# Kernel optimization log

Hardware: AMD Instinct MI355X
Metric: run time of the kernel (lower is better)

Reference implementation:

```python
"""Hybrid decoder trunk: parallel head groups (Hymba-style) of a chunked gated-DeltaNet linear attention
and a causal multi-scale pooling mixer sharing one combined input projection and one output projection,
followed by a gated MLP with a causal depthwise convolution (ConvFFN), pre-RMSNorm, plain residual adds
and one final RMSNorm.

Inputs:  x (BATCH, SEQ, D_MODEL) float32, per-layer parameters stacked over a leading DEPTH axis.
Output:  (BATCH, SEQ, D_MODEL).
"""
import math
import jax, jax.numpy as jnp
from jax import lax

D_MODEL = 2048
BATCH = 4
SEQ = 2048
DEPTH = 1

MIX_WIDTH = D_MODEL
DN_WIDTH = MIX_WIDTH // 2
DN_HEAD_DIM = 128
DN_HEADS = DN_WIDTH // DN_HEAD_DIM
POOL_WIDTH = MIX_WIDTH - DN_WIDTH
POOL_WINDOWS = (2, 4, 8, 16)
POOL_GROUPS = len(POOL_WINDOWS)
POOL_GROUP_DIM = POOL_WIDTH // POOL_GROUPS
SHORT_CONV = 4
CHUNK = 64
D_FF = 5632
FFN_CONV = 3
EPS = 1e-6
IN_WIDTH = 4 * DN_WIDTH + 2 * DN_HEADS + POOL_WIDTH


def rms_norm(x, w):
    xf = x.astype(jnp.float32)
    y = xf * lax.rsqrt(jnp.mean(xf * xf, axis=-1, keepdims=True) + EPS)
    return (y * w.astype(jnp.float32)).astype(x.dtype)


def l2norm(x):
    return x * lax.rsqrt(jnp.sum(x * x, axis=-1, keepdims=True) + EPS)


def causal_dwconv(x, w, b=None):
    K = w.shape[0]
    S = x.shape[1]
    xp = jnp.pad(x, ((0, 0), (K - 1, 0), (0, 0)))
    y = w[0] * xp[:, :S]
    for j in range(1, K):
        y = y + w[j] * xp[:, j:j + S]
    if b is not None:
        y = y + b
    return y


def chunk_gated_delta_rule(q, k, v, beta, g):
    """Gated delta rule S_t = exp(g_t)(I - b_t k_t k_t^T) S_{t-1} + b_t k_t v_t^T, o_t = S_t^T q_t.
    q,k (B,H,S,dk) l2-normalised, v (B,H,S,dv), beta,g (B,H,S); all float32. Returns (B,H,S,dv)."""
    B, H, S, dk = q.shape
    dv = v.shape[-1]
    n = S // CHUNK
    q = q * (dk ** -0.5)
    rs = lambda t: t.reshape(B, H, n, CHUNK, *t.shape[3:])
    q, k, v, beta, g = rs(q), rs(k), rs(v), rs(beta), rs(g)
    g = jnp.cumsum(g, axis=-1)
    k_beta = k * beta[..., None]
    v_beta = v * beta[..., None]
    idx = jnp.arange(CHUNK)
    causal = idx[:, None] >= idx[None, :]
    strict = idx[:, None] > idx[None, :]
    decay = jnp.exp(jnp.where(causal, g[..., :, None] - g[..., None, :], -jnp.inf))
    L = jnp.where(strict, jnp.einsum('bhncd,bhnmd->bhncm', k_beta, k) * decay, 0.0)
    eye = jnp.eye(CHUNK, dtype=q.dtype)
    rhs = jnp.concatenate([v_beta, k_beta * jnp.exp(g)[..., None]], axis=-1)
    sol = lax.linalg.triangular_solve(L + eye, rhs, left_side=True, lower=True, unit_diagonal=True)
    value, k_cum = sol[..., :dv], sol[..., dv:]
    qk = jnp.einsum('bhncd,bhnmd->bhncm', q, k) * decay
    q_g = q * jnp.exp(g)[..., None]
    k_tail = k * jnp.exp(g[..., -1:] - g)[..., None]
    g_last = jnp.exp(g[..., -1])
    xs = tuple(jnp.moveaxis(t, 2, 0) for t in (qk, q_g, k_tail, value, k_cum, g_last))

    def step(state, inp):
        qk_c, qg_c, kt_c, v_c, kc_c, gl_c = inp
        v_new = v_c - jnp.einsum('bhcd,bhde->bhce', kc_c, state)
        o = jnp.einsum('bhcd,bhde->bhce', qg_c, state) + jnp.einsum('bhcm,bhme->bhce', qk_c, v_new)
        state = state * gl_c[..., None, None] + jnp.einsum('bhcd,bhce->bhde', kt_c, v_new)
        return state, o

    state0 = jnp.zeros((B, H, dk, dv), dtype=q.dtype)
    _, o = lax.scan(step, state0, xs)
    return jnp.moveaxis(o, 0, 2).reshape(B, H, S, dv)


def multiscale_pool(u, pool_w, pool_scale):
    """Causal PoolFormer token mixer: per channel group, trailing-window mean (window 2/4/8/16,
    cumulative-sum form, count excludes padding) minus the token, per-group linear map, per-channel scale."""
    B, S, _ = u.shape
    uf = u.astype(jnp.float32).reshape(B, S, POOL_GROUPS, POOL_GROUP_DIM)
    csum = jnp.cumsum(uf, axis=1)
    pos = jnp.arange(1, S + 1, dtype=jnp.float32)[None, :, None]
    pooled = []
    for gi, w in enumerate(POOL_WINDOWS):
        c = csum[:, :, gi]
        prev = jnp.pad(c, ((0, 0), (w, 0), (0, 0)))[:, :S]
        pooled.append((c - prev) / jnp.minimum(pos, float(w)) - uf[:, :, gi])
    d = jnp.stack(pooled, axis=2)
    y = jnp.einsum('bsgc,gcd->bsgd', d, pool_w.astype(jnp.float32)).reshape(B, S, POOL_WIDTH)
    return (y * pool_scale.astype(jnp.float32)).astype(u.dtype)


def hybrid_layer(x, norm1_w, w_in, conv_qkv_w, a_log, dt_bias, out_norm_w, pool_w, pool_scale,
                 w_out, norm2_w, w_up, conv_ffn_w, conv_ffn_b, w_down):
    B, S, _ = x.shape
    f32 = jnp.float32
    h = rms_norm(x, norm1_w)
    proj = h @ w_in
    cuts = [3 * DN_WIDTH, 4 * DN_WIDTH, 4 * DN_WIDTH + DN_HEADS, 4 * DN_WIDTH + 2 * DN_HEADS]
    qkv, z, beta_logit, a_logit, u = jnp.split(proj, cuts, axis=-1)
    qkv = jax.nn.silu(causal_dwconv(qkv, conv_qkv_w))
    q, k, v = jnp.split(qkv, 3, axis=-1)
    to_heads = lambda t: t.reshape(B, S, DN_HEADS, DN_HEAD_DIM).transpose(0, 2, 1, 3).astype(f32)
    q = l2norm(to_heads(q))
    k = l2norm(to_heads(k))
    v = to_heads(v)
    beta = jax.nn.sigmoid(beta_logit.astype(f32)).transpose(0, 2, 1)
    g = (-jnp.exp(a_log.astype(f32)) *
         jax.nn.softplus(a_logit.astype(f32) + dt_bias.astype(f32))).transpose(0, 2, 1)
    o = chunk_gated_delta_rule(q, k, v, beta, g).transpose(0, 2, 1, 3)
    o = rms_norm(o, out_norm_w) * jax.nn.silu(z.reshape(B, S, DN_HEADS, DN_HEAD_DIM).astype(f32))
    o_dn = o.reshape(B, S, DN_WIDTH).astype(x.dtype)
    o_pool = multiscale_pool(u, pool_w, pool_scale)
    x = x + jnp.concatenate([o_dn, o_pool], axis=-1) @ w_out
    h = rms_norm(x, norm2_w)
    up = causal_dwconv(h @ w_up, conv_ffn_w, conv_ffn_b)
    gate, val = jnp.split(up, 2, axis=-1)
    x = x + (jax.nn.silu(gate) * val) @ w_down
    return x


def setup_inputs(seed: int = 0) -> dict:
    key = jax.random.key(seed)
    ks = jax.random.split(key, 17)
    nrm = lambda k, shape, s: jax.random.normal(k, shape, dtype=jnp.float32) * s
    L = DEPTH
    dt = jnp.exp(jax.random.uniform(ks[5], (L, DN_HEADS), minval=math.log(1e-3), maxval=math.log(0.1)))
    return {
        "x": nrm(ks[0], (BATCH, SEQ, D_MODEL), 1.0),
        "norm1_w": 1.0 + nrm(ks[1], (L, D_MODEL), 0.02),
        "w_in": nrm(ks[2], (L, D_MODEL, IN_WIDTH), D_MODEL ** -0.5),
        "conv_qkv_w": nrm(ks[3], (L, SHORT_CONV, 3 * DN_WIDTH), SHORT_CONV ** -0.5),
        "a_log": jnp.log(jax.random.uniform(ks[4], (L, DN_HEADS), minval=1.0, maxval=16.0)),
        "dt_bias": dt + jnp.log(-jnp.expm1(-dt)),
        "out_norm_w": 1.0 + nrm(ks[6], (L, DN_HEAD_DIM), 0.02),
        "pool_w": nrm(ks[7], (L, POOL_GROUPS, POOL_GROUP_DIM, POOL_GROUP_DIM), POOL_GROUP_DIM ** -0.5),
        "pool_scale": 1.0 + nrm(ks[8], (L, POOL_WIDTH), 0.02),
        "w_out": nrm(ks[9], (L, MIX_WIDTH, D_MODEL), MIX_WIDTH ** -0.5),
        "norm2_w": 1.0 + nrm(ks[10], (L, D_MODEL), 0.02),
        "w_up": nrm(ks[11], (L, D_MODEL, 2 * D_FF), D_MODEL ** -0.5),
        "conv_ffn_w": nrm(ks[12], (L, FFN_CONV, 2 * D_FF), FFN_CONV ** -0.5),
        "conv_ffn_b": nrm(ks[13], (L, 2 * D_FF), 0.01),
        "w_down": nrm(ks[14], (L, D_FF, D_MODEL), D_FF ** -0.5),
        "final_norm_w": 1.0 + nrm(ks[15], (D_MODEL,), 0.02),
    }


def reference(x, norm1_w, w_in, conv_qkv_w, a_log, dt_bias, out_norm_w, pool_w, pool_scale,
              w_out, norm2_w, w_up, conv_ffn_w, conv_ffn_b, w_down, final_norm_w):
    for l in range(DEPTH):
        x = hybrid_layer(x, norm1_w[l], w_in[l], conv_qkv_w[l], a_log[l], dt_bias[l], out_norm_w[l],
                         pool_w[l], pool_scale[l], w_out[l], norm2_w[l], w_up[l], conv_ffn_w[l],
                         conv_ffn_b[l], w_down[l])
    return rms_norm(x, final_norm_w)
```

## Files before the change

kernel.hip:

```cpp
#include <hip/hip_runtime.h>
#include <hip/hip_cooperative_groups.h>
#include <cstdio>
#include <cstdint>
namespace cg = cooperative_groups;

#ifndef ONE_LAUNCH
#define ONE_LAUNCH 1
#endif

#ifndef PLIST
#define PLIST 0,1,2,3,4,5,6,7,8
#endif
#define LAS __attribute__((address_space(3)))
typedef unsigned short bf16_t;
typedef short bf16x8 __attribute__((ext_vector_type(8)));
typedef float f32x4 __attribute__((ext_vector_type(4)));
typedef float f32x2 __attribute__((ext_vector_type(2)));
typedef float f32x16 __attribute__((ext_vector_type(16)));
typedef unsigned u32x4 __attribute__((ext_vector_type(4)));
typedef unsigned u32x2 __attribute__((ext_vector_type(2)));
typedef __bf16 bf16x2_t __attribute__((ext_vector_type(2)));

__device__ __forceinline__ unsigned pk2(float lo, float hi) { f32x2 v = {lo, hi}; bf16x2_t r = __builtin_convertvector(v, bf16x2_t); return __builtin_bit_cast(unsigned, r); }
__device__ __forceinline__ float bflo(unsigned w) { return __uint_as_float(w << 16); }
__device__ __forceinline__ float bfhi(unsigned w) { return __uint_as_float(w & 0xffff0000u); }
__device__ __forceinline__ float silu_f(float x) { return x / (1.0f + __expf(-x)); }

constexpr int SEQ = 2048, DM = 2048, MTOK = 8192;
constexpr int NH = 8, HD = 128, CH = 64, NCH = SEQ / CH;
constexpr int DFF = 5632, NUP = 2 * DFF;
constexpr int INW = 5136, NPROJ = 5120, N1 = 5376;
constexpr float EPS = 1e-6f;

constexpr size_t OFF_WIN = 0;
constexpr size_t OFF_WOUT = OFF_WIN + (size_t)N1 * DM * 2;
constexpr size_t OFF_WUP = OFF_WOUT + (size_t)DM * DM * 2;
constexpr size_t OFF_XB = OFF_WUP + (size_t)NUP * DM * 2;
constexpr size_t OFF_ACT = 0;
constexpr size_t OFF_WDOWN = OFF_XB + (size_t)MTOK * DM * 2;
constexpr size_t OFF_POOLT = OFF_WDOWN + (size_t)DM * DFF * 2;
constexpr size_t OFF_LOGIT = OFF_POOLT + 4 * 256 * 256 * 2;
constexpr size_t OFF_RSTD1 = OFF_LOGIT + (size_t)MTOK * 16 * 4;
constexpr size_t OFF_SSQ2 = OFF_RSTD1 + MTOK * 4;
constexpr size_t OFF_SSQ3 = OFF_SSQ2 + MTOK * 4;
constexpr size_t OFF_GLAST = OFF_SSQ3 + MTOK * 4;
constexpr size_t OFF_BAR = OFF_GLAST + 4096;
constexpr size_t OFF_B = ((OFF_BAR + 16384 + 1048575) / 1048576) * 1048576;
constexpr size_t OFF_UP = OFF_B;
constexpr size_t OFF_PROJ = OFF_B;
constexpr size_t CHUNK_BYTES = 32768 + 16384 * 3 + 8192;
constexpr size_t OFF_CHUNK = OFF_PROJ + (size_t)MTOK * NPROJ * 2;
constexpr size_t OFF_DPOOL = OFF_CHUNK + 1024 * CHUNK_BYTES;
constexpr size_t OFF_MIX = OFF_DPOOL + (size_t)MTOK * 1024 * 2;
constexpr size_t WS_END = OFF_MIX + (size_t)MTOK * DM * 2;
static_assert(OFF_ACT + (size_t)MTOK * DFF * 2 <= OFF_WDOWN, "act overlay");
static_assert(OFF_UP + (size_t)MTOK * NUP * 2 <= WS_END, "up overlay");

constexpr int LDS_BYTES = 147456, LDS_MISC = 147200;
static_assert(WS_END <= 369098752, "workspace budget");


#define XB_TMO      128
#define XB_XCNT(j)  (256  + 64 * (j))
#define XB_XSUB(j)  (1280 + 64 * (j))
#define XB_XGEN(j)  (2304 + 64 * (j))
#define XB_TOP      3328
#define XB_TOPGEN   3392
#define XCD_BAR_WORDS 3456
#define XB_SPIN_CAP (1u << 18)
__device__ __forceinline__ unsigned xb_ld(unsigned* p)              { return __hip_atomic_load(p, __ATOMIC_RELAXED, __HIP_MEMORY_SCOPE_AGENT); }
__device__ __forceinline__ unsigned xb_add(unsigned* p, unsigned v) { return __hip_atomic_fetch_add(p, v, __ATOMIC_RELAXED, __HIP_MEMORY_SCOPE_AGENT); }
__device__ __forceinline__ unsigned xb_xcc_id() { return (unsigned)__builtin_amdgcn_s_getreg((3 << 11) | 20) & 0xFu; }
#define XB_SPIN(cond, bar) do { unsigned _sp = 0; while (cond) { __builtin_amdgcn_s_sleep(1); \
    if ((++_sp & 255u) == 0u) { if (xb_ld(&(bar)[XB_TMO])) break; if (_sp > XB_SPIN_CAP) { atomicAdd(&(bar)[XB_TMO], 1u); break; } } } } while (0)
struct XcdBarrier { unsigned* bar; unsigned x; volatile LAS unsigned* st; };
__device__ __forceinline__ XcdBarrier xcd_barrier_post(unsigned* bar, volatile LAS unsigned* st) {
    XcdBarrier b; b.bar = bar; b.x = xb_xcc_id(); b.st = st;
    if (threadIdx.x == 0) (void)xb_add(&bar[XB_XCNT(b.x)], 1u);
    return b;
}
__device__ __forceinline__ void xcd_barrier_complete(unsigned* bar, unsigned x, unsigned& nloc, unsigned& nx) {
    const unsigned G = gridDim.x * gridDim.y * gridDim.z;
    unsigned sum, cnt, mine, sp = 0u;
// ... 270 lines not shown
        const f32x4* xr = (const f32x4*)(p.in[I_X] + (size_t)m * DM) + lane; f32x4 v[8]; float s = 0.f;
#pragma unroll
        for (int j = 0; j < 8; ++j) { v[j] = xr[64 * j]; s += (v[j][0] * v[j][0] + v[j][1] * v[j][1]) + (v[j][2] * v[j][2] + v[j][3] * v[j][3]); }
        s = wave_sum(s);
        if (lane == 0) rstd1[m] = rsqrtf(s * (1.0f / DM) + EPS);
        u32x2* o = (u32x2*)(XB + (size_t)m * DM) + lane;
#pragma unroll
        for (int j = 0; j < 8; ++j) { u32x2 w; w.x = pk2(v[j][0], v[j][1]); w.y = pk2(v[j][2], v[j][3]); o[64 * j] = w; }
    }
}


__device__ __forceinline__ void phase_prep2(const Params& p, LAS unsigned char* lds, int vw, int nvw) {
    const int lane = threadIdx.x & 63, wave = threadIdx.x >> 6;
    LAS float* scr = (LAS float*)(lds + wave * 16640);
    bf16_t* WupT = (bf16_t*)(p.ws + OFF_WUP); bf16_t* WdownT = (bf16_t*)(p.ws + OFF_WDOWN);
    constexpr int I_U = 32 * 176, I_D = 88 * 32;
    for (int it = vw; it < I_U + I_D; it += nvw) {
        if (it < I_U) { const int kb = it / 176, nb = it % 176; tr64_item(p.in[I_WUP], NUP, 64 * nb, WupT, DM, 64 * nb, 64 * kb, p.in[I_N2W], nullptr, scr, lane); }
        else { const int r = it - I_U, kb = r / 32, nb = r % 32; tr64_item(p.in[I_WDOWN], DM, 64 * nb, WdownT, DFF, 64 * nb, 64 * kb, nullptr, nullptr, scr, lane); }
    }
}

constexpr int CP_K = 0, CP_V = 33792, CP_L = 67584, CP_QB = 84992, CP_KH = 102400, CP_KL = 119808, CP_MISC = 137216;
__device__ __forceinline__ bf16x8 ld_b128(const LAS unsigned char* p) { return *(const LAS bf16x8*)p; }
__device__ __forceinline__ void chunk_prep(const Params& p, LAS unsigned char* lds, int item) {
    const int tid = threadIdx.x, lane = tid & 63, wave = __builtin_amdgcn_readfirstlane(tid >> 6);
    const int b = item >> 8, h = (item >> 5) & 7, n = item & 31;
    const int t0 = b * SEQ + n * CH, tl0 = n * CH;
    unsigned char* ws = p.ws;
    const bf16_t* proj = (const bf16_t*)(ws + OFF_PROJ);
    const float* logits = (const float*)(ws + OFF_LOGIT);
    unsigned char* cb = ws + OFF_CHUNK + (size_t)item * CHUNK_BYTES;
    float* value_o = (float*)cb; bf16_t* kcum_o = (bf16_t*)(cb + 32768); bf16_t* qg_o = (bf16_t*)(cb + 49152); bf16_t* ktT_o = (bf16_t*)(cb + 65536); bf16_t* qk_o = (bf16_t*)(cb + 81920);
    LAS float* kS = (LAS float*)(lds + CP_K); LAS float* vS = (LAS float*)(lds + CP_V); LAS float* Ls = (LAS float*)(lds + CP_L);
    LAS float* betaS = (LAS float*)(lds + CP_MISC); LAS float* gcS = betaS + 64; LAS float* sclk = betaS + 128; LAS float* egS = betaS + 192; LAS float* etS = betaS + 256;
    const float* cw = p.in[I_CONVQ];
    if (wave == 7) {
        const float lb = logits[(size_t)(t0 + lane) * 16 + h], la = logits[(size_t)(t0 + lane) * 16 + 8 + h];
        const float beta = 1.0f / (1.0f + __expf(-lb));
        const float x = la + p.in[I_DTB][h];
        const float sp = fmaxf(x, 0.f) + log1pf(__expf(-fabsf(x)));
        float g = -__expf(p.in[I_ALOG][h]) * sp;
#pragma unroll
        for (int o = 1; o < 64; o <<= 1) { const float t = __shfl_up(g, o); if (lane >= o) g += t; }
        const float gl = __shfl(g, 63);
        const float eg = __expf(g);
        betaS[lane] = beta; gcS[lane] = g; sclk[lane] = beta * eg; egS[lane] = eg; etS[lane] = __expf(gl - g);
        if (lane == 63) ((float*)(ws + OFF_GLAST))[item] = eg;
    }
#pragma unroll
    for (int kk = 0; kk < 6; ++kk) {
        const int it = tid + 512 * kk;
        const int mat = kk >> 1, r = (it & 1023) >> 4, c = (it & 15) * 8;
        const int col = mat * 1024 + h * HD + c;
        float a[8];
#pragma unroll
        for (int e = 0; e < 8; ++e) a[e] = 0.f;
#pragma unroll
        for (int j = 0; j < 4; ++j) {
            const int dt = r - 3 + j; const bool ok = (tl0 + dt >= 0);
            const u32x4 raw = *(const u32x4*)(proj + (size_t)(t0 + (ok ? dt : 0)) * NPROJ + col);
            const float msk = ok ? 1.0f : 0.0f;
            const f32x4 w0 = *(const f32x4*)(cw + j * 3072 + col) * msk, w1 = *(const f32x4*)(cw + j * 3072 + col + 4) * msk;
            a[0] += w0[0] * bflo(raw.x); a[1] += w0[1] * bfhi(raw.x); a[2] += w0[2] * bflo(raw.y); a[3] += w0[3] * bfhi(raw.y);
            a[4] += w1[0] * bflo(raw.z); a[5] += w1[1] * bfhi(raw.z); a[6] += w1[2] * bflo(raw.w); a[7] += w1[3] * bfhi(raw.w);
        }
// ... 39 lines not shown
                }
            }
        }
        const int jj = 32 * tj + r; const float gj = gcS[jj];
#pragma unroll
        for (int i = 0; i < 16; ++i) {
            const int ii = 32 * ti + (i & 3) + 8 * (i >> 2) + 4 * hh;
            const float dec = (ii >= jj) ? __expf(gcS[ii] - gj) : 0.f;
            if (half == 0) Ls[ii * 68 + jj] = (ii > jj) ? betaS[ii] * acc[i] * dec : 0.f;
            else { const unsigned w = pk2(acc[i] * dec, 0.f); qk_o[ii * 64 + jj] = (bf16_t)(w & 0xffffu); }
        }
    }
    __syncthreads();
    if (tid < 256) {
        const int c = tid;
        unsigned msb = (c < 128) ? (unsigned)(CP_V + 4 * c) : (unsigned)(CP_K + 4 * (c - 128)), sclb = (c < 128) ? (unsigned)CP_MISC : (unsigned)(CP_MISC + 512), lsb = CP_L;
        asm volatile("" : "+v"(msb), "+v"(sclb), "+v"(lsb));
        const LAS float* Msrc = (const LAS float*)(lds + msb);
        const LAS float* scl = (const LAS float*)(lds + sclb);
        const LAS float* Lsr = (const LAS float*)(lds + lsb);
        float sol[64];
#pragma unroll
        for (int i = 0; i < 64; ++i) {
            float a = Msrc[i * 132] * scl[i];
#pragma unroll
            for (int j4 = 0; j4 < i; j4 += 4) {
                const f32x4 l = *(const LAS f32x4*)(Lsr + i * 68 + j4);
                a -= l[0] * sol[j4];
                if (j4 + 1 < i) a -= l[1] * sol[j4 + 1];
                if (j4 + 2 < i) a -= l[2] * sol[j4 + 2];
                if (j4 + 3 < i) a -= l[3] * sol[j4 + 3];
            }
            sol[i] = a;
            if (c < 128) value_o[i * 128 + c] = a;
            else { const unsigned w = pk2(-a, 0.f); kcum_o[i * 128 + (c - 128)] = (bf16_t)(w & 0xffffu); }
        }
    } else {
        const int t = tid - 256;
        for (int it = t; it < 1024; it += 256) { const int i = it >> 4, c = (it & 15) * 8; const float e = egS[i];
            const u32x4 q = *(const LAS u32x4*)(lds + CP_QB + i * 272 + c * 2);
            u32x4 w; w.x = pk2(bflo(q.x) * e, bfhi(q.x) * e); w.y = pk2(bflo(q.y) * e, bfhi(q.y) * e); w.z = pk2(bflo(q.z) * e, bfhi(q.z) * e); w.w = pk2(bflo(q.w) * e, bfhi(q.w) * e);
            *(u32x4*)(qg_o + i * 128 + c) = w; }
        for (int it = t; it < 1024; it += 256) { const int d = it & 127, i0 = (it >> 7) * 8; float v[8];
#pragma unroll
            for (int e = 0; e < 8; ++e) v[e] = kS[(i0 + e) * 132 + d] * etS[i0 + e];
            u32x4 w; w.x = pk2(v[0], v[1]); w.y = pk2(v[2], v[3]); w.z = pk2(v[4], v[5]); w.w = pk2(v[6], v[7]);
            *(u32x4*)(ktT_o + d * 64 + i0) = w; }
    }
    __syncthreads();
}
__device__ __forceinline__ void pool_diff(const Params& p) {
    unsigned char* ws = p.ws;
    const bf16_t* proj = (const bf16_t*)(ws + OFF_PROJ); bf16_t* dp = (bf16_t*)(ws + OFF_DPOOL);
    for (int it = blockIdx.x * 512 + threadIdx.x; it < MTOK * 128; it += gridDim.x * 512) {
        const int t = it >> 7, c = (it & 127) * 8, g = c >> 8, w = 2 << g, tl = t & (SEQ - 1);
        const int cnt = (tl + 1 < w) ? tl + 1 : w;
        const bf16_t* src = proj + (size_t)t * NPROJ + 4096 + c;
        float s[8], u0[8];
        { const u32x4 raw = *(const u32x4*)src; u0[0] = bflo(raw.x); u0[1] = bfhi(raw.x); u0[2] = bflo(raw.y); u0[3] = bfhi(raw.y); u0[4] = bflo(raw.z); u0[5] = bfhi(raw.z); u0[6] = bflo(raw.w); u0[7] = bfhi(raw.w); }
#pragma unroll
        for (int e = 0; e < 8; ++e) s[e] = u0[e];
        for (int j = 1; j < cnt; ++j) { const u32x4 raw = *(const u32x4*)(src - (size_t)j * NPROJ);
            s[0] += bflo(raw.x); s[1] += bfhi(raw.x); s[2] += bflo(raw.y); s[3] += bfhi(raw.y); s[4] += bflo(raw.z); s[5] += bfhi(raw.z); s[6] += bflo(raw.w); s[7] += bfhi(raw.w); }
        const float inv = 1.0f / (float)cnt;
        u32x4 o; o.x = pk2(s[0] * inv - u0[0], s[1] * inv - u0[1]); o.y = pk2(s[2] * inv - u0[2], s[3] * inv - u0[3]); o.z = pk2(s[4] * inv - u0[4], s[5] * inv - u0[5]); o.w = pk2(s[6] * inv - u0[6], s[7] * inv - u0[7]);
        *(u32x4*)(dp + (size_t)t * 1024 + c) = o;
    }
}

constexpr int SC_KC = 0, SC_QG = 16896, SC_KT = 33792, SC_QK = 51200, SC_OT = 59904;
__device__ __forceinline__ bf16x8 packh(const f32x16& x, int s) {
    u32x4 r; r.x = pk2(x[8 * s + 0], x[8 * s + 1]); r.y = pk2(x[8 * s + 2], x[8 * s + 3]); r.z = pk2(x[8 * s + 4], x[8 * s + 5]); r.w = pk2(x[8 * s + 6], x[8 * s + 7]);
    return __builtin_bit_cast(bf16x8, r);
}
__device__ __forceinline__ bf16x8 frag_rd(const LAS unsigned char* base, int byteoff) {
    const u32x2 lo = *(const LAS u32x2*)(base + byteoff), hi = *(const LAS u32x2*)(base + byteoff + 16);
    u32x4 r; r.x = lo.x; r.y = lo.y; r.z = hi.x; r.w = hi.y; return __builtin_bit_cast(bf16x8, r);
}
#define SC_BAR() do { asm volatile("s_waitcnt lgkmcnt(0)" ::: "memory"); __builtin_amdgcn_s_barrier(); asm volatile("" ::: "memory"); } while (0)
__device__ __forceinline__ void scan_compute(const Params& p, LAS unsigned char* lds, int bh, int wave, int lane) {
    unsigned char* ws = p.ws;
    const float* glast = (const float*)(ws + OFF_GLAST) + bh * 32;
    const int r = lane & 31, hh = lane >> 5;
    const unsigned char* cb0 = ws + OFF_CHUNK + (size_t)(bh * 32) * CHUNK_BYTES;
    const int voff = (4 * hh) * 128 + 32 * wave + r;
    f32x16 S[4]; bf16x8 Sb[8]; f32x16 vn[2];
#pragma unroll
    for (int i = 0; i < 4; ++i)
#pragma unroll
        for (int e = 0; e < 16; ++e) S[i][e] = 0.f;
#pragma unroll
    for (int i = 0; i < 8; ++i) Sb[i] = (bf16x8){0, 0, 0, 0, 0, 0, 0, 0};
    {
        const float* val = (const float*)cb0 + voff;
#pragma unroll
        for (int mi = 0; mi < 2; ++mi)
#pragma unroll
            for (int i = 0; i < 16; ++i) vn[mi][i] = val[(32 * mi + (i & 3) + 8 * (i >> 2)) * 128];
    }
    SC_BAR();
    for (int n = 0; n < NCH; ++n) {
        LAS float* oT = (LAS float*)(lds + SC_OT + (n & 1) * 33792);
        f32x16 vnx[2];
        {
            const int nn = (n + 1 < NCH) ? n + 1 : n;
            const float* val = (const float*)(cb0 + (size_t)nn * CHUNK_BYTES) + voff;
#pragma unroll
            for (int mi = 0; mi < 2; ++mi)
#pragma unroll
                for (int i = 0; i < 16; ++i) vnx[mi][i] = val[(32 * mi + (i & 3) + 8 * (i >> 2)) * 128];
        }
        const float gl = glast[n];
        f32x16 o[2];
#pragma unroll
        for (int mi = 0; mi < 2; ++mi) {
#pragma unroll
            for (int e = 0; e < 16; ++e) o[mi][e] = 0.f;
#pragma unroll
            for (int ks = 0; ks < 8; ++ks) {
                const int off = (32 * mi + r) * 264 + (16 * ks + 4 * hh) * 2;
                vn[mi] = __builtin_amdgcn_mfma_f32_32x32x16_bf16(frag_rd(lds + SC_KC, off), Sb[ks], vn[mi], 0, 0, 0);
                o[mi] = __builtin_amdgcn_mfma_f32_32x32x16_bf16(frag_rd(lds + SC_QG, off), Sb[ks], o[mi], 0, 0, 0);
            }
        }
        bf16x8 vb[4];
#pragma unroll
        for (int ks = 0; ks < 4; ++ks) vb[ks] = packh(vn[ks >> 1], ks & 1);
#pragma unroll
        for (int mi = 0; mi < 2; ++mi)
#pragma unroll
            for (int ks = 0; ks < 4; ++ks)
                o[mi] = __builtin_amdgcn_mfma_f32_32x32x16_bf16(frag_rd(lds + SC_QK, (32 * mi + r) * 136 + (16 * ks + 4 * hh) * 2), vb[ks], o[mi], 0, 0, 0);
#pragma unroll
        for (int mi = 0; mi < 2; ++mi)
#pragma unroll
            for (int i = 0; i < 16; ++i) oT[(32 * mi + (i & 3) + 8 * (i >> 2) + 4 * hh) * 132 + 32 * wave + r] = o[mi][i];
#pragma unroll
        for (int mt = 0; mt < 4; ++mt) {
            S[mt] = S[mt] * gl;
#pragma unroll
            for (int ks = 0; ks < 4; ++ks)
                S[mt] = __builtin_amdgcn_mfma_f32_32x32x16_bf16(frag_rd(lds + SC_KT, (32 * mt + r) * 136 + (16 * ks + 4 * hh) * 2), vb[ks], S[mt], 0, 0, 0);
            Sb[2 * mt] = packh(S[mt], 0); Sb[2 * mt + 1] = packh(S[mt], 1);
        }
        vn[0] = vnx[0]; vn[1] = vnx[1];
        SC_BAR();
        SC_BAR();
    }
}
__device__ __forceinline__ void scan_finalize(const LAS float* oP, const u32x4 (&zr)[4], const float (&onw)[32], bf16_t* mp) {
    f32x4 v[8]; float ss = 0.f;
#pragma unroll
    for (int e = 0; e < 8; ++e) { v[e] = *(const LAS f32x4*)(oP + 4 * e); ss += (v[e][0] * v[e][0] + v[e][1] * v[e][1]) + (v[e][2] * v[e][2] + v[e][3] * v[e][3]); }
    ss += __shfl_xor(ss, 1); ss += __shfl_xor(ss, 2);
    const float rs = rsqrtf(ss * (1.0f / HD) + EPS);
#pragma unroll
    for (int q = 0; q < 4; ++q) {
        const f32x4 a = v[2 * q] * rs, c2 = v[2 * q + 1] * rs; const u32x4 z = zr[q];
        u32x4 w;
        w.x = pk2(a[0] * onw[8 * q + 0] * silu_f(bflo(z.x)), a[1] * onw[8 * q + 1] * silu_f(bfhi(z.x)));
        w.y = pk2(a[2] * onw[8 * q + 2] * silu_f(bflo(z.y)), a[3] * onw[8 * q + 3] * silu_f(bfhi(z.y)));
        w.z = pk2(c2[0] * onw[8 * q + 4] * silu_f(bflo(z.z)), c2[1] * onw[8 * q + 5] * silu_f(bfhi(z.z)));
        w.w = pk2(c2[2] * onw[8 * q + 6] * silu_f(bflo(z.w)), c2[3] * onw[8 * q + 7] * silu_f(bfhi(z.w)));
        *(u32x4*)(mp + 8 * q) = w;
    }
}
__device__ __forceinline__ void scan_loader(const Params& p, LAS unsigned char* lds, int bh, int lt) {
    unsigned char* ws = p.ws;
    const int b = bh >> 3, h = bh & 7;
    const bf16_t* proj = (const bf16_t*)(ws + OFF_PROJ); bf16_t* mix = (bf16_t*)(ws + OFF_MIX);
    const unsigned char* src0 = ws + OFF_CHUNK + (size_t)(bh * 32) * CHUNK_BYTES + 32768 + lt * 16;
    const int frow = lt >> 2, fpart = lt & 3;
    int sdst[14];
#pragma unroll
    for (int i = 0; i < 14; ++i) {
        int q = lt + 256 * i;
        if (i < 4) sdst[i] = SC_KC + (q >> 4) * 264 + (q & 15) * 16;
        else if (i < 8) { q -= 1024; sdst[i] = SC_QG + (q >> 4) * 264 + (q & 15) * 16; }
        else if (i < 12) { q -= 2048; sdst[i] = SC_KT + (q >> 3) * 136 + (q & 7) * 16; }
        else { q -= 3072; sdst[i] = SC_QK + (q >> 3) * 136 + (q & 7) * 16; }
    }
    float onw[32];
#pragma unroll
    for (int e = 0; e < 32; ++e) onw[e] = p.in[I_ONW][32 * fpart + e];
    u32x4 stg[14];
#pragma unroll
    for (int i = 0; i < 14; ++i) stg[i] = *(const u32x4*)(src0 + i * 4096);
#pragma unroll
    for (int i = 0; i < 14; ++i) { *(LAS u32x2*)(lds + sdst[i]) = (u32x2){stg[i].x, stg[i].y}; *(LAS u32x2*)(lds + sdst[i] + 8) = (u32x2){stg[i].z, stg[i].w}; }
    SC_BAR();
    const bf16_t* zbase = proj + (size_t)(b * SEQ + frow) * NPROJ + 3072 + h * HD + 32 * fpart;
    bf16_t* mbase = mix + (size_t)(b * SEQ + frow) * DM + h * HD + 32 * fpart;
    for (int n = 0; n < NCH; ++n) {
        u32x4 zr[4];
        if (n >= 1) {
#pragma unroll
            for (int q = 0; q < 4; ++q) zr[q] = *(const u32x4*)(zbase + (size_t)(n - 1) * CH * NPROJ + 8 * q);
        }
        {
            const int nn = (n + 1 < NCH) ? n + 1 : n;
#pragma unroll
            for (int i = 0; i < 14; ++i) stg[i] = *(const u32x4*)(src0 + (size_t)nn * CHUNK_BYTES + i * 4096);
        }
        if (n >= 1) scan_finalize((const LAS float*)(lds + SC_OT + ((n - 1) & 1) * 33792) + frow * 132 + 32 * fpart, zr, onw, mbase + (size_t)(n - 1) * CH * DM);
        SC_BAR();
        if (n + 1 < NCH) {
#pragma unroll
            for (int i = 0; i < 14; ++i) { *(LAS u32x2*)(lds + sdst[i]) = (u32x2){stg[i].x, stg[i].y}; *(LAS u32x2*)(lds + sdst[i] + 8) = (u32x2){stg[i].z, stg[i].w}; }
        }
        SC_BAR();
    }
    {
        u32x4 zr[4];
#pragma unroll
        for (int q = 0; q < 4; ++q) zr[q] = *(const u32x4*)(zbase + (size_t)(NCH - 1) * CH * NPROJ + 8 * q);
        scan_finalize((const LAS float*)(lds + SC_OT + ((NCH - 1) & 1) * 33792) + frow * 132 + 32 * fpart, zr, onw, mbase + (size_t)(NCH - 1) * CH * DM);
    }
}
__device__ __forceinline__ void scan_phase(const Params& p, LAS unsigned char* lds, int bh) {
    const int tid = threadIdx.x, wave = __builtin_amdgcn_readfirstlane(tid >> 6);
    if (wave < 4) scan_compute(p, lds, bh, wave, tid & 63);
    else scan_loader(p, lds, bh, tid & 255);
    __syncthreads();
}

__device__ __forceinline__ void act_phase(const Params& p) {
    unsigned char* ws = p.ws;
    const bf16_t* up = (const bf16_t*)(ws + OFF_UP); bf16_t* act = (bf16_t*)(ws + OFF_ACT);
    const float* cw = p.in[I_CONVF]; const float* cbias = p.in[I_CONVFB];
    constexpr int NCG = DFF / 8, RB = 32;
    for (int it = blockIdx.x * 512 + threadIdx.x; it < (MTOK / RB) * NCG; it += gridDim.x * 512) {
        const int cgp = it % NCG, rb = it / NCG, c = cgp * 8, t0 = rb * RB;
        float wg[3][8], wv[3][8], bg[8], bv[8];
#pragma unroll
        for (int j = 0; j < 3; ++j)
#pragma unroll
            for (int e = 0; e < 8; ++e) { wg[j][e] = cw[j * NUP + c + e]; wv[j][e] = cw[j * NUP + DFF + c + e]; }
#pragma unroll
        for (int e = 0; e < 8; ++e) { bg[e] = cbias[c + e]; bv[e] = cbias[DFF + c + e]; }
        float g2[8], g1[8], v2[8], v1[8];
        const bool first = ((t0 & (SEQ - 1)) == 0);
#pragma unroll
        for (int e = 0; e < 8; ++e) { g2[e] = 0.f; g1[e] = 0.f; v2[e] = 0.f; v1[e] = 0.f; }
        if (!first) {
            const u32x4 a = *(const u32x4*)(up + (size_t)(t0 - 2) * NUP + c), b2 = *(const u32x4*)(up + (size_t)(t0 - 1) * NUP + c);
            const u32x4 cc = *(const u32x4*)(up + (size_t)(t0 - 2) * NUP + DFF + c), d = *(const u32x4*)(up + (size_t)(t0 - 1) * NUP + DFF + c);
            g2[0] = bflo(a.x); g2[1] = bfhi(a.x); g2[2] = bflo(a.y); g2[3] = bfhi(a.y); g2[4] = bflo(a.z); g2[5] = bfhi(a.z); g2[6] = bflo(a.w); g2[7] = bfhi(a.w);
            g1[0] = bflo(b2.x); g1[1] = bfhi(b2.x); g1[2] = bflo(b2.y); g1[3] = bfhi(b2.y); g1[4] = bflo(b2.z); g1[5] = bfhi(b2.z); g1[6] = bflo(b2.w); g1[7] = bfhi(b2.w);
            v2[0] = bflo(cc.x); v2[1] = bfhi(cc.x); v2[2] = bflo(cc.y); v2[3] = bfhi(cc.y); v2[4] = bflo(cc.z); v2[5] = bfhi(cc.z); v2[6] = bflo(cc.w); v2[7] = bfhi(cc.w);
            v1[0] = bflo(d.x); v1[1] = bfhi(d.x); v1[2] = bflo(d.y); v1[3] = bfhi(d.y); v1[4] = bflo(d.z); v1[5] = bfhi(d.z); v1[6] = bflo(d.w); v1[7] = bfhi(d.w);
        }
#pragma unroll 4
        for (int rr = 0; rr < RB; ++rr) {
            const int t = t0 + rr;
            const u32x4 a = *(const u32x4*)(up + (size_t)t * NUP + c), d = *(const u32x4*)(up + (size_t)t * NUP + DFF + c);
            float g0[8] = {bflo(a.x), bfhi(a.x), bflo(a.y), bfhi(a.y), bflo(a.z), bfhi(a.z), bflo(a.w), bfhi(a.w)};
            float v0[8] = {bflo(d.x), bfhi(d.x), bflo(d.y), bfhi(d.y), bflo(d.z), bfhi(d.z), bflo(d.w), bfhi(d.w)};
            float o[8];
#pragma unroll
            for (int e = 0; e < 8; ++e) {
                const float G = wg[0][e] * g2[e] + wg[1][e] * g1[e] + wg[2][e] * g0[e] + bg[e];
                const float V = wv[0][e] * v2[e] + wv[1][e] * v1[e] + wv[2][e] * v0[e] + bv[e];
                o[e] = silu_f(G) * V; g2[e] = g1[e]; g1[e] = g0[e]; v2[e] = v1[e]; v1[e] = v0[e];
// ... 118 lines not shown
```

Before: 1.170 ms.

## Stage delta-rule values as bf16 via LDS and restructure the chunk scan pipeline

Chunk prep now writes the solved values transposed in bf16 rather than fp32, which shrinks the per-chunk workspace. The scan loader stages those values through LDS along with the other operands, double-buffered in registers two chunks ahead. The compute waves read values and per-chunk decay from LDS and registers instead of issuing strided global loads, and interleave fragment reads with MFMAs behind explicit schedule barriers. The pooling difference is changed to unrolled masked loads, and the ConvFFN row block is halved. Together these cut global traffic and latency in the scan, at the cost of more register pressure and lower value precision.

Result: faster. 1.111 ms (-5.0%).

```diff
diff --git a/kernel.hip b/kernel.hip
--- a/kernel.hip
+++ b/kernel.hip
@@ -48,7 +48,7 @@
 constexpr size_t OFF_B = ((OFF_BAR + 16384 + 1048575) / 1048576) * 1048576;
 constexpr size_t OFF_UP = OFF_B;
 constexpr size_t OFF_PROJ = OFF_B;
-constexpr size_t CHUNK_BYTES = 32768 + 16384 * 3 + 8192;
+constexpr size_t CHUNK_BYTES = 16384 * 4 + 8192;
 constexpr size_t OFF_CHUNK = OFF_PROJ + (size_t)MTOK * NPROJ * 2;
 constexpr size_t OFF_DPOOL = OFF_CHUNK + 1024 * CHUNK_BYTES;
 constexpr size_t OFF_MIX = OFF_DPOOL + (size_t)MTOK * 1024 * 2;
@@ -385,7 +385,7 @@
     const bf16_t* proj = (const bf16_t*)(ws + OFF_PROJ);
     const float* logits = (const float*)(ws + OFF_LOGIT);
     unsigned char* cb = ws + OFF_CHUNK + (size_t)item * CHUNK_BYTES;
-    float* value_o = (float*)cb; bf16_t* kcum_o = (bf16_t*)(cb + 32768); bf16_t* qg_o = (bf16_t*)(cb + 49152); bf16_t* ktT_o = (bf16_t*)(cb + 65536); bf16_t* qk_o = (bf16_t*)(cb + 81920);
+    bf16_t* valT_o = (bf16_t*)cb; bf16_t* kcum_o = (bf16_t*)(cb + 16384); bf16_t* qg_o = (bf16_t*)(cb + 32768); bf16_t* ktT_o = (bf16_t*)(cb + 49152); bf16_t* qk_o = (bf16_t*)(cb + 65536);
     LAS float* kS = (LAS float*)(lds + CP_K); LAS float* vS = (LAS float*)(lds + CP_V); LAS float* Ls = (LAS float*)(lds + CP_L);
     LAS float* betaS = (LAS float*)(lds + CP_MISC); LAS float* gcS = betaS + 64; LAS float* sclk = betaS + 128; LAS float* egS = betaS + 192; LAS float* etS = betaS + 256;
     const float* cw = p.in[I_CONVQ];
@@ -491,8 +491,12 @@
                 if (j4 + 3 < i) a -= l[3] * sol[j4 + 3];
             }
             sol[i] = a;
-            if (c < 128) value_o[i * 128 + c] = a;
-            else { const unsigned w = pk2(-a, 0.f); kcum_o[i * 128 + (c - 128)] = (bf16_t)(w & 0xffffu); }
+            if (c >= 128) { const unsigned w = pk2(-a, 0.f); kcum_o[i * 128 + (c - 128)] = (bf16_t)(w & 0xffffu); }
+        }
+        if (c < 128) {
+#pragma unroll
+            for (int q = 0; q < 8; ++q) { u32x4 w; w.x = pk2(sol[8 * q], sol[8 * q + 1]); w.y = pk2(sol[8 * q + 2], sol[8 * q + 3]); w.z = pk2(sol[8 * q + 4], sol[8 * q + 5]); w.w = pk2(sol[8 * q + 6], sol[8 * q + 7]);
+                *(u32x4*)(valT_o + c * 64 + 8 * q) = w; }
         }
     } else {
         const int t = tid - 256;
@@ -515,19 +519,24 @@
         const int t = it >> 7, c = (it & 127) * 8, g = c >> 8, w = 2 << g, tl = t & (SEQ - 1);
         const int cnt = (tl + 1 < w) ? tl + 1 : w;
         const bf16_t* src = proj + (size_t)t * NPROJ + 4096 + c;
-        float s[8], u0[8];
-        { const u32x4 raw = *(const u32x4*)src; u0[0] = bflo(raw.x); u0[1] = bfhi(raw.x); u0[2] = bflo(raw.y); u0[3] = bfhi(raw.y); u0[4] = bflo(raw.z); u0[5] = bfhi(raw.z); u0[6] = bflo(raw.w); u0[7] = bfhi(raw.w); }
-#pragma unroll
-        for (int e = 0; e < 8; ++e) s[e] = u0[e];
-        for (int j = 1; j < cnt; ++j) { const u32x4 raw = *(const u32x4*)(src - (size_t)j * NPROJ);
-            s[0] += bflo(raw.x); s[1] += bfhi(raw.x); s[2] += bflo(raw.y); s[3] += bfhi(raw.y); s[4] += bflo(raw.z); s[5] += bfhi(raw.z); s[6] += bflo(raw.w); s[7] += bfhi(raw.w); }
+        u32x4 raw[16];
+#pragma unroll
+        for (int j = 0; j < 16; ++j) raw[j] = *(const u32x4*)(src - (size_t)((j < cnt) ? j : 0) * NPROJ);
+        float s[8];
+#pragma unroll
+        for (int e = 0; e < 8; ++e) s[e] = 0.f;
+#pragma unroll
+        for (int j = 15; j >= 1; --j) { const float m = (j < cnt) ? 1.0f : 0.0f;
+            s[0] += m * bflo(raw[j].x); s[1] += m * bfhi(raw[j].x); s[2] += m * bflo(raw[j].y); s[3] += m * bfhi(raw[j].y); s[4] += m * bflo(raw[j].z); s[5] += m * bfhi(raw[j].z); s[6] += m * bflo(raw[j].w); s[7] += m * bfhi(raw[j].w); }
+        const float u0[8] = {bflo(raw[0].x), bfhi(raw[0].x), bflo(raw[0].y), bfhi(raw[0].y), bflo(raw[0].z), bfhi(raw[0].z), bflo(raw[0].w), bfhi(raw[0].w)};
         const float inv = 1.0f / (float)cnt;
-        u32x4 o; o.x = pk2(s[0] * inv - u0[0], s[1] * inv - u0[1]); o.y = pk2(s[2] * inv - u0[2], s[3] * inv - u0[3]); o.z = pk2(s[4] * inv - u0[4], s[5] * inv - u0[5]); o.w = pk2(s[6] * inv - u0[6], s[7] * inv - u0[7]);
+        u32x4 o; o.x = pk2((s[0] + u0[0]) * inv - u0[0], (s[1] + u0[1]) * inv - u0[1]); o.y = pk2((s[2] + u0[2]) * inv - u0[2], (s[3] + u0[3]) * inv - u0[3]);
+        o.z = pk2((s[4] + u0[4]) * inv - u0[4], (s[5] + u0[5]) * inv - u0[5]); o.w = pk2((s[6] + u0[6]) * inv - u0[6], (s[7] + u0[7]) * inv - u0[7]);
         *(u32x4*)(dp + (size_t)t * 1024 + c) = o;
     }
 }
 
-constexpr int SC_KC = 0, SC_QG = 16896, SC_KT = 33792, SC_QK = 51200, SC_OT = 59904;
+constexpr int SC_KC = 0, SC_QG = 16896, SC_KT = 33792, SC_QK = 51200, SC_VT = 59904, SC_OT = 77312, SC_ONW = 144896;
 __device__ __forceinline__ bf16x8 packh(const f32x16& x, int s) {
     u32x4 r; r.x = pk2(x[8 * s + 0], x[8 * s + 1]); r.y = pk2(x[8 * s + 2], x[8 * s + 3]); r.z = pk2(x[8 * s + 4], x[8 * s + 5]); r.w = pk2(x[8 * s + 6], x[8 * s + 7]);
     return __builtin_bit_cast(bf16x8, r);
@@ -539,10 +548,9 @@
 #define SC_BAR() do { asm volatile("s_waitcnt lgkmcnt(0)" ::: "memory"); __builtin_amdgcn_s_barrier(); asm volatile("" ::: "memory"); } while (0)
 __device__ __forceinline__ void scan_compute(const Params& p, LAS unsigned char* lds, int bh, int wave, int lane) {
     unsigned char* ws = p.ws;
-    const float* glast = (const float*)(ws + OFF_GLAST) + bh * 32;
     const int r = lane & 31, hh = lane >> 5;
     const unsigned char* cb0 = ws + OFF_CHUNK + (size_t)(bh * 32) * CHUNK_BYTES;
-    const int voff = (4 * hh) * 128 + 32 * wave + r;
+    float glv = ((const float*)(ws + OFF_GLAST))[bh * 32 + (lane & 31)];
     f32x16 S[4]; bf16x8 Sb[8]; f32x16 vn[2];
 #pragma unroll
     for (int i = 0; i < 4; ++i)
@@ -550,64 +558,76 @@
         for (int e = 0; e < 16; ++e) S[i][e] = 0.f;
 #pragma unroll
     for (int i = 0; i < 8; ++i) Sb[i] = (bf16x8){0, 0, 0, 0, 0, 0, 0, 0};
-    {
-        const float* val = (const float*)cb0 + voff;
-#pragma unroll
-        for (int mi = 0; mi < 2; ++mi)
-#pragma unroll
-            for (int i = 0; i < 16; ++i) vn[mi][i] = val[(32 * mi + (i & 3) + 8 * (i >> 2)) * 128];
-    }
+    asm volatile("s_waitcnt vmcnt(0)" : "+v"(glv));
     SC_BAR();
+    const int vto = (32 * wave + r) * 136 + 8 * hh;
+    const int fo132 = r * 264 + 8 * hh, fo68 = r * 136 + 8 * hh;
+#define FRQ(base, mi, ks) frag_rd(lds + (base), fo132 + (mi) * (32 * 264) + (ks) * 32)
+#define FRK(base, mi, ks) frag_rd(lds + (base), fo68 + (mi) * (32 * 136) + (ks) * 32)
+#define MF(a, b_, c) c = __builtin_amdgcn_mfma_f32_32x32x16_bf16(a, b_, c, 0, 0, 0)
+#define SB0 __builtin_amdgcn_sched_barrier(0)
     for (int n = 0; n < NCH; ++n) {
         LAS float* oT = (LAS float*)(lds + SC_OT + (n & 1) * 33792);
-        f32x16 vnx[2];
-        {
-            const int nn = (n + 1 < NCH) ? n + 1 : n;
-            const float* val = (const float*)(cb0 + (size_t)nn * CHUNK_BYTES) + voff;
-#pragma unroll
-            for (int mi = 0; mi < 2; ++mi)
-#pragma unroll
-                for (int i = 0; i < 16; ++i) vnx[mi][i] = val[(32 * mi + (i & 3) + 8 * (i >> 2)) * 128];
-        }
-        const float gl = glast[n];
+        const float gl = __builtin_bit_cast(float, __builtin_amdgcn_readlane(__builtin_bit_cast(int, glv), n));
         f32x16 o[2];
 #pragma unroll
-        for (int mi = 0; mi < 2; ++mi) {
+        for (int mi = 0; mi < 2; ++mi)
 #pragma unroll
             for (int e = 0; e < 16; ++e) o[mi][e] = 0.f;
-#pragma unroll
-            for (int ks = 0; ks < 8; ++ks) {
-                const int off = (32 * mi + r) * 264 + (16 * ks + 4 * hh) * 2;
-                vn[mi] = __builtin_amdgcn_mfma_f32_32x32x16_bf16(frag_rd(lds + SC_KC, off), Sb[ks], vn[mi], 0, 0, 0);
-                o[mi] = __builtin_amdgcn_mfma_f32_32x32x16_bf16(frag_rd(lds + SC_QG, off), Sb[ks], o[mi], 0, 0, 0);
-            }
-        }
+        bf16x8 f0[4], f1[4];
+#pragma unroll
+        for (int mi = 0; mi < 2; ++mi)
+#pragma unroll
+            for (int g4 = 0; g4 < 4; ++g4) { const u32x2 w = *(const LAS u32x2*)(lds + SC_VT + vto + (32 * mi + 8 * g4) * 2);
+                vn[mi][4 * g4 + 0] = bflo(w.x); vn[mi][4 * g4 + 1] = bfhi(w.x); vn[mi][4 * g4 + 2] = bflo(w.y); vn[mi][4 * g4 + 3] = bfhi(w.y); }
+        f0[0] = FRQ(SC_QG, 0, 0); f0[1] = FRQ(SC_QG, 1, 0); f0[2] = FRQ(SC_QG, 0, 1); f0[3] = FRQ(SC_QG, 1, 1); SB0;
+        f1[0] = FRQ(SC_QG, 0, 2); f1[1] = FRQ(SC_QG, 1, 2); f1[2] = FRQ(SC_QG, 0, 3); f1[3] = FRQ(SC_QG, 1, 3); SB0;
+        MF(f0[0], Sb[0], o[0]); MF(f0[1], Sb[0], o[1]); MF(f0[2], Sb[1], o[0]); MF(f0[3], Sb[1], o[1]); S[0] = S[0] * gl; SB0;
+        f0[0] = FRQ(SC_QG, 0, 4); f0[1] = FRQ(SC_QG, 1, 4); f0[2] = FRQ(SC_QG, 0, 5); f0[3] = FRQ(SC_QG, 1, 5); SB0;
+        MF(f1[0], Sb[2], o[0]); MF(f1[1], Sb[2], o[1]); MF(f1[2], Sb[3], o[0]); MF(f1[3], Sb[3], o[1]); S[1] = S[1] * gl; SB0;
+        f1[0] = FRQ(SC_QG, 0, 6); f1[1] = FRQ(SC_QG, 1, 6); f1[2] = FRQ(SC_QG, 0, 7); f1[3] = FRQ(SC_QG, 1, 7); SB0;
+        MF(f0[0], Sb[4], o[0]); MF(f0[1], Sb[4], o[1]); MF(f0[2], Sb[5], o[0]); MF(f0[3], Sb[5], o[1]); S[2] = S[2] * gl; SB0;
+        f0[0] = FRQ(SC_KC, 0, 0); f0[1] = FRQ(SC_KC, 1, 0); f0[2] = FRQ(SC_KC, 0, 1); f0[3] = FRQ(SC_KC, 1, 1); SB0;
+        MF(f1[0], Sb[6], o[0]); MF(f1[1], Sb[6], o[1]); MF(f1[2], Sb[7], o[0]); MF(f1[3], Sb[7], o[1]); S[3] = S[3] * gl; SB0;
+        f1[0] = FRQ(SC_KC, 0, 2); f1[1] = FRQ(SC_KC, 1, 2); f1[2] = FRQ(SC_KC, 0, 3); f1[3] = FRQ(SC_KC, 1, 3); SB0;
+        MF(f0[0], Sb[0], vn[0]); MF(f0[1], Sb[0], vn[1]); MF(f0[2], Sb[1], vn[0]); MF(f0[3], Sb[1], vn[1]); SB0;
+        f0[0] = FRQ(SC_KC, 0, 4); f0[1] = FRQ(SC_KC, 1, 4); f0[2] = FRQ(SC_KC, 0, 5); f0[3] = FRQ(SC_KC, 1, 5); SB0;
+        MF(f1[0], Sb[2], vn[0]); MF(f1[1], Sb[2], vn[1]); MF(f1[2], Sb[3], vn[0]); MF(f1[3], Sb[3], vn[1]); SB0;
+        f1[0] = FRQ(SC_KC, 0, 6); f1[1] = FRQ(SC_KC, 1, 6); f1[2] = FRQ(SC_KC, 0, 7); f1[3] = FRQ(SC_KC, 1, 7); SB0;
+        MF(f0[0], Sb[4], vn[0]); MF(f0[1], Sb[4], vn[1]); MF(f0[2], Sb[5], vn[0]); MF(f0[3], Sb[5], vn[1]); SB0;
+        f0[0] = FRK(SC_QK, 0, 0); f0[1] = FRK(SC_QK, 1, 0); f0[2] = FRK(SC_QK, 0, 1); f0[3] = FRK(SC_QK, 1, 1); SB0;
+        MF(f1[0], Sb[6], vn[0]); MF(f1[1], Sb[6], vn[1]); MF(f1[2], Sb[7], vn[0]); MF(f1[3], Sb[7], vn[1]); SB0;
+        f1[0] = FRK(SC_QK, 0, 2); f1[1] = FRK(SC_QK, 1, 2); f1[2] = FRK(SC_QK, 0, 3); f1[3] = FRK(SC_QK, 1, 3); SB0;
         bf16x8 vb[4];
 #pragma unroll
         for (int ks = 0; ks < 4; ++ks) vb[ks] = packh(vn[ks >> 1], ks & 1);
+        SB0;
+        MF(f0[0], vb[0], o[0]); MF(f0[1], vb[0], o[1]); MF(f0[2], vb[1], o[0]); MF(f0[3], vb[1], o[1]); SB0;
+        f0[0] = FRK(SC_KT, 0, 0); f0[1] = FRK(SC_KT, 1, 0); f0[2] = FRK(SC_KT, 2, 0); f0[3] = FRK(SC_KT, 3, 0); SB0;
+        MF(f1[0], vb[2], o[0]); MF(f1[1], vb[2], o[1]); MF(f1[2], vb[3], o[0]); MF(f1[3], vb[3], o[1]); SB0;
+        f1[0] = FRK(SC_KT, 0, 1); f1[1] = FRK(SC_KT, 1, 1); f1[2] = FRK(SC_KT, 2, 1); f1[3] = FRK(SC_KT, 3, 1); SB0;
+        MF(f0[0], vb[0], S[0]); MF(f0[1], vb[0], S[1]); MF(f0[2], vb[0], S[2]); MF(f0[3], vb[0], S[3]); SB0;
+        f0[0] = FRK(SC_KT, 0, 2); f0[1] = FRK(SC_KT, 1, 2); f0[2] = FRK(SC_KT, 2, 2); f0[3] = FRK(SC_KT, 3, 2);
 #pragma unroll
         for (int mi = 0; mi < 2; ++mi)
 #pragma unroll
-            for (int ks = 0; ks < 4; ++ks)
-                o[mi] = __builtin_amdgcn_mfma_f32_32x32x16_bf16(frag_rd(lds + SC_QK, (32 * mi + r) * 136 + (16 * ks + 4 * hh) * 2), vb[ks], o[mi], 0, 0, 0);
-#pragma unroll
-        for (int mi = 0; mi < 2; ++mi)
-#pragma unroll
             for (int i = 0; i < 16; ++i) oT[(32 * mi + (i & 3) + 8 * (i >> 2) + 4 * hh) * 132 + 32 * wave + r] = o[mi][i];
-#pragma unroll
-        for (int mt = 0; mt < 4; ++mt) {
-            S[mt] = S[mt] * gl;
-#pragma unroll
-            for (int ks = 0; ks < 4; ++ks)
-                S[mt] = __builtin_amdgcn_mfma_f32_32x32x16_bf16(frag_rd(lds + SC_KT, (32 * mt + r) * 136 + (16 * ks + 4 * hh) * 2), vb[ks], S[mt], 0, 0, 0);
-            Sb[2 * mt] = packh(S[mt], 0); Sb[2 * mt + 1] = packh(S[mt], 1);
-        }
-        vn[0] = vnx[0]; vn[1] = vnx[1];
+        SB0;
+        MF(f1[0], vb[1], S[0]); MF(f1[1], vb[1], S[1]); MF(f1[2], vb[1], S[2]); MF(f1[3], vb[1], S[3]); SB0;
+        f1[0] = FRK(SC_KT, 0, 3); f1[1] = FRK(SC_KT, 1, 3); f1[2] = FRK(SC_KT, 2, 3); f1[3] = FRK(SC_KT, 3, 3); SB0;
+        MF(f0[0], vb[2], S[0]); MF(f0[1], vb[2], S[1]); MF(f0[2], vb[2], S[2]); MF(f0[3], vb[2], S[3]); SB0;
+        MF(f1[0], vb[3], S[0]); MF(f1[1], vb[3], S[1]); MF(f1[2], vb[3], S[2]); MF(f1[3], vb[3], S[3]); SB0;
+#pragma unroll
+        for (int mt = 0; mt < 4; ++mt) { Sb[2 * mt] = packh(S[mt], 0); Sb[2 * mt + 1] = packh(S[mt], 1); }
         SC_BAR();
         SC_BAR();
     }
-}
-__device__ __forceinline__ void scan_finalize(const LAS float* oP, const u32x4 (&zr)[4], const float (&onw)[32], bf16_t* mp) {
+#undef FRQ
+#undef FRK
+#undef MF
+#undef SB0
+}
+__device__ __forceinline__ void scan_finalize(const LAS float* oP, const u32x4 (&zr)[4], const LAS float* onw, bf16_t* mp) {
     f32x4 v[8]; float ss = 0.f;
 #pragma unroll
     for (int e = 0; e < 8; ++e) { v[e] = *(const LAS f32x4*)(oP + 4 * e); ss += (v[e][0] * v[e][0] + v[e][1] * v[e][1]) + (v[e][2] * v[e][2] + v[e][3] * v[e][3]); }
@@ -628,53 +648,43 @@
     unsigned char* ws = p.ws;
     const int b = bh >> 3, h = bh & 7;
     const bf16_t* proj = (const bf16_t*)(ws + OFF_PROJ); bf16_t* mix = (bf16_t*)(ws + OFF_MIX);
-    const unsigned char* src0 = ws + OFF_CHUNK + (size_t)(bh * 32) * CHUNK_BYTES + 32768 + lt * 16;
+    const unsigned char* src0 = ws + OFF_CHUNK + (size_t)(bh * 32) * CHUNK_BYTES + lt * 16;
     const int frow = lt >> 2, fpart = lt & 3;
-    int sdst[14];
-#pragma unroll
-    for (int i = 0; i < 14; ++i) {
-        int q = lt + 256 * i;
-        if (i < 4) sdst[i] = SC_KC + (q >> 4) * 264 + (q & 15) * 16;
-        else if (i < 8) { q -= 1024; sdst[i] = SC_QG + (q >> 4) * 264 + (q & 15) * 16; }
-        else if (i < 12) { q -= 2048; sdst[i] = SC_KT + (q >> 3) * 136 + (q & 7) * 16; }
-        else { q -= 3072; sdst[i] = SC_QK + (q >> 3) * 136 + (q & 7) * 16; }
-    }
-    float onw[32];
-#pragma unroll
-    for (int e = 0; e < 32; ++e) onw[e] = p.in[I_ONW][32 * fpart + e];
-    u32x4 stg[14];
-#pragma unroll
-    for (int i = 0; i < 14; ++i) stg[i] = *(const u32x4*)(src0 + i * 4096);
-#pragma unroll
-    for (int i = 0; i < 14; ++i) { *(LAS u32x2*)(lds + sdst[i]) = (u32x2){stg[i].x, stg[i].y}; *(LAS u32x2*)(lds + sdst[i] + 8) = (u32x2){stg[i].z, stg[i].w}; }
+    const int b132 = (lt >> 4) * 264 + (lt & 15) * 16, b68 = (lt >> 3) * 136 + (lt & 7) * 16, bvt = SC_VT + b68;
+    if (lt < 32) *(LAS f32x4*)(lds + SC_ONW + lt * 16) = *(const f32x4*)(p.in[I_ONW] + 4 * lt);
+    u32x4 sA[18], sB[18];
+#define SC_LOAD(dst, nn) do { const unsigned char* _s = src0 + (size_t)((nn) < NCH ? (nn) : NCH - 1) * CHUNK_BYTES; _Pragma("unroll") for (int i = 0; i < 18; ++i) dst[i] = *(const u32x4*)(_s + i * 4096); } while (0)
+#define SC_DST(i) ((i) < 4 ? bvt + ((i) & 3) * 4352 : (i) < 8 ? SC_KC + b132 + ((i) & 3) * 4224 : (i) < 12 ? SC_QG + b132 + ((i) & 3) * 4224 : (i) < 16 ? SC_KT + b68 + ((i) & 3) * 4352 : SC_QK + b68 + ((i) & 3) * 4352)
+#define SC_STORE(srcv) do { _Pragma("unroll") for (int i = 0; i < 18; ++i) { *(LAS u32x2*)(lds + SC_DST(i)) = (u32x2){srcv[i].x, srcv[i].y}; *(LAS u32x2*)(lds + SC_DST(i) + 8) = (u32x2){srcv[i].z, srcv[i].w}; } } while (0)
+    const LAS float* onwp = (const LAS float*)(lds + SC_ONW) + 32 * fpart;
+    SC_LOAD(sA, 0); SC_LOAD(sB, 1);
+    SC_STORE(sA);
     SC_BAR();
     const bf16_t* zbase = proj + (size_t)(b * SEQ + frow) * NPROJ + 3072 + h * HD + 32 * fpart;
     bf16_t* mbase = mix + (size_t)(b * SEQ + frow) * DM + h * HD + 32 * fpart;
-    for (int n = 0; n < NCH; ++n) {
-        u32x4 zr[4];
-        if (n >= 1) {
-#pragma unroll
-            for (int q = 0; q < 4; ++q) zr[q] = *(const u32x4*)(zbase + (size_t)(n - 1) * CH * NPROJ + 8 * q);
-        }
-        {
-            const int nn = (n + 1 < NCH) ? n + 1 : n;
-#pragma unroll
-            for (int i = 0; i < 14; ++i) stg[i] = *(const u32x4*)(src0 + (size_t)nn * CHUNK_BYTES + i * 4096);
-        }
-        if (n >= 1) scan_finalize((const LAS float*)(lds + SC_OT + ((n - 1) & 1) * 33792) + frow * 132 + 32 * fpart, zr, onw, mbase + (size_t)(n - 1) * CH * DM);
+    u32x4 zr[4];
+#pragma unroll
+    for (int q = 0; q < 4; ++q) zr[q] = *(const u32x4*)(zbase + 8 * q);
+    for (int n = 0; n < NCH; n += 2) {
+        SC_LOAD(sA, n + 2);
+        if (n >= 1) scan_finalize((const LAS float*)(lds + SC_OT + ((n - 1) & 1) * 33792) + frow * 132 + 32 * fpart, zr, onwp, mbase + (size_t)(n - 1) * CH * DM);
+#pragma unroll
+        for (int q = 0; q < 4; ++q) zr[q] = *(const u32x4*)(zbase + (size_t)n * CH * NPROJ + 8 * q);
         SC_BAR();
-        if (n + 1 < NCH) {
-#pragma unroll
-            for (int i = 0; i < 14; ++i) { *(LAS u32x2*)(lds + sdst[i]) = (u32x2){stg[i].x, stg[i].y}; *(LAS u32x2*)(lds + sdst[i] + 8) = (u32x2){stg[i].z, stg[i].w}; }
-        }
+        SC_STORE(sB);
         SC_BAR();
-    }
-    {
-        u32x4 zr[4];
-#pragma unroll
-        for (int q = 0; q < 4; ++q) zr[q] = *(const u32x4*)(zbase + (size_t)(NCH - 1) * CH * NPROJ + 8 * q);
-        scan_finalize((const LAS float*)(lds + SC_OT + ((NCH - 1) & 1) * 33792) + frow * 132 + 32 * fpart, zr, onw, mbase + (size_t)(NCH - 1) * CH * DM);
-    }
+        SC_LOAD(sB, n + 3);
+        scan_finalize((const LAS float*)(lds + SC_OT + (n & 1) * 33792) + frow * 132 + 32 * fpart, zr, onwp, mbase + (size_t)n * CH * DM);
+#pragma unroll
+        for (int q = 0; q < 4; ++q) zr[q] = *(const u32x4*)(zbase + (size_t)(n + 1) * CH * NPROJ + 8 * q);
+        SC_BAR();
+        SC_STORE(sA);
+        SC_BAR();
+    }
+    scan_finalize((const LAS float*)(lds + SC_OT + ((NCH - 1) & 1) * 33792) + frow * 132 + 32 * fpart, zr, onwp, mbase + (size_t)(NCH - 1) * CH * DM);
+#undef SC_LOAD
+#undef SC_STORE
+#undef SC_DST
 }
 __device__ __forceinline__ void scan_phase(const Params& p, LAS unsigned char* lds, int bh) {
     const int tid = threadIdx.x, wave = __builtin_amdgcn_readfirstlane(tid >> 6);
@@ -687,7 +697,7 @@
     unsigned char* ws = p.ws;
     const bf16_t* up = (const bf16_t*)(ws + OFF_UP); bf16_t* act = (bf16_t*)(ws + OFF_ACT);
     const float* cw = p.in[I_CONVF]; const float* cbias = p.in[I_CONVFB];
-    constexpr int NCG = DFF / 8, RB = 32;
+    constexpr int NCG = DFF / 8, RB = 16;
     for (int it = blockIdx.x * 512 + threadIdx.x; it < (MTOK / RB) * NCG; it += gridDim.x * 512) {
         const int cgp = it % NCG, rb = it / NCG, c = cgp * 8, t0 = rb * RB;
         float wg[3][8], wv[3][8], bg[8], bv[8];
```
